# Optimization experiments

Measured on AMD Instinct MI355X. Metric: run time of the kernel, lower is better.

Reference implementation:

```python
"""One inference step of a hybrid decoder layer stack (Hymba-style parallel head groups).

Each layer: x + W_o [ GLA_heads(RMSNorm(x)) ; ConformerConv_groups(RMSNorm(x)) ]  (one combined input
projection whose columns are partitioned between the two mixers, one output projection), then
x + SwiGLU(RMSNorm(x)).  A final RMSNorm ends the trunk.

Inputs:
  x_prompt   (BATCH, SEQ, D_MODEL)         new sequences, positions 0..SEQ-1
  x_sample   (DEC_BATCH, DEC_SEQ, D_MODEL) new tokens at positions PAST_LEN..PAST_LEN+DEC_SEQ-1
  state_gla  (DEPTH, DEC_BATCH, N_HEADS_A, HEAD_K, HEAD_V)  GLA recurrent matrix state
  state_conv (DEPTH, DEC_BATCH, CONV_W-1, D_CONV)           last CONV_W-1 GLU outputs (depthwise conv input)
  weights (leading DEPTH axis except norm_final)
Outputs (tuple):
  y_prompt          (BATCH, SEQ, D_MODEL)
  y_sample          (DEC_BATCH, DEC_SEQ, D_MODEL)
  new_gla_prompt    (DEPTH, BATCH, N_HEADS_A, HEAD_K, HEAD_V)
  new_conv_prompt   (DEPTH, BATCH, CONV_W-1, D_CONV)
  new_gla_sample    (DEPTH, DEC_BATCH, N_HEADS_A, HEAD_K, HEAD_V)
  new_conv_sample   (DEPTH, DEC_BATCH, CONV_W-1, D_CONV)
"""
import jax, jax.numpy as jnp
from jax import lax
import numpy as np

D_MODEL = 2048
BATCH = 4
SEQ = 2048
DEPTH = 1
DEC_BATCH = 128
DEC_SEQ = 1

D_MIX = D_MODEL
D_A = D_MIX // 2
D_CONV = D_MIX - D_A
N_HEADS_A = 4
HEAD_V = D_A // N_HEADS_A
D_K = D_A // 2
HEAD_K = D_K // N_HEADS_A
GATE_RANK = 16
GATE_NORM = 16.0
CHUNK = 16
CONV_W = 31
D_FF = ((8 * D_MODEL // 3 + 255) // 256) * 256
IN_SIZES = (D_K, D_K, D_A, GATE_RANK, D_A, 2 * D_CONV)
IN_COLS = sum(IN_SIZES)
IN_SPLITS = tuple(int(s) for s in np.cumsum(IN_SIZES)[:-1])
RMS_EPS = 1e-6
LN_EPS = 1e-5


def rmsnorm(x, g):
    xf = x.astype(jnp.float32)
    y = xf * lax.rsqrt(jnp.mean(xf * xf, axis=-1, keepdims=True) + RMS_EPS)
    return (y * g.astype(jnp.float32)).astype(x.dtype)


def layernorm(x, g, b):
    xf = x.astype(jnp.float32)
    mu = jnp.mean(xf, axis=-1, keepdims=True)
    xc = xf - mu
    y = xc * lax.rsqrt(jnp.mean(xc * xc, axis=-1, keepdims=True) + LN_EPS)
    return (y * g.astype(jnp.float32) + b.astype(jnp.float32)).astype(x.dtype)


def gla_recurrence(q, k, v, log_a, s0):
    """Per-token gated linear attention S_t = diag(a_t) S_{t-1} + k_t^T v_t, o_t = q_t S_t,
    evaluated in chunks of CHUNK tokens (exact per-token causality inside each chunk).
    q,k,log_a: (B,T,H,DK); v: (B,T,H,DV); s0: (B,H,DK,DV). Returns o (B,T,H,DV) f32, S (B,H,DK,DV) f32."""
    B, T, H, DK = q.shape
    DV = v.shape[-1]
    n = -(-T // CHUNK)
    pad = n * CHUNK - T
    padf = lambda a: jnp.pad(a.astype(jnp.float32), ((0, 0), (0, pad), (0, 0), (0, 0)))
    to_chunks = lambda a: padf(a).reshape(B, n, CHUNK, H, a.shape[-1]).transpose(1, 0, 3, 2, 4)
    qc, kc, vc, gc = to_chunks(q), to_chunks(k), to_chunks(v), to_chunks(log_a)
    causal = jnp.tril(jnp.ones((CHUNK, CHUNK), dtype=bool))[:, :, None]

    def step(S, inp):
        qi, ki, vi, gi = inp
        b = jnp.cumsum(gi, axis=-2)
        diff = b[..., :, None, :] - b[..., None, :, :]
        decay = jnp.exp(jnp.where(causal, diff, -jnp.inf))
        A = jnp.einsum('bhid,bhjd,bhijd->bhij', qi, ki, decay)
        o = jnp.einsum('bhij,bhjv->bhiv', A, vi) + jnp.einsum('bhid,bhdv->bhiv', qi * jnp.exp(b), S)
        b_last = b[..., -1:, :]
        S = jnp.exp(b_last[..., 0, :])[..., None] * S + jnp.einsum(
            'bhjd,bhjv->bhdv', ki * jnp.exp(b_last - b), vi)
        return S, o

    S, o = lax.scan(step, s0.astype(jnp.float32), (qc, kc, vc, gc))
    o = o.transpose(1, 0, 3, 2, 4).reshape(B, n * CHUNK, H, DV)[:, :T]
    return o, S


def causal_depthwise_conv(u, buf, w, b):
    """u: (B,T,C) new rows; buf: (B,CONV_W-1,C) previous rows; w: (CONV_W,C); b: (C,)."""
    full = jnp.concatenate([buf.astype(u.dtype), u], axis=1)
    y = lax.conv_general_dilated(
        full, w.astype(u.dtype)[:, None, :], window_strides=(1,), padding='VALID',
        dimension_numbers=('NWC', 'WIO', 'NWC'), feature_group_count=u.shape[-1])
    return y + b.astype(u.dtype), full[:, -(CONV_W - 1):]


def hybrid_layer(x, s_gla, s_conv, norm_mix, w_in, w_gate_up, b_gate, gla_norm,
                 conv_w, conv_b, conv_ln_g, conv_ln_b, w_out, norm_ffn, w_ffn_in, w_ffn_out):
    B, T, _ = x.shape
    h = rmsnorm(x, norm_mix)
    z = h @ w_in
    q, k, v, g_lr, g_out, u = jnp.split(z, IN_SPLITS, axis=-1)
    q = q.reshape(B, T, N_HEADS_A, HEAD_K) * (HEAD_K ** -0.5)
    k = k.reshape(B, T, N_HEADS_A, HEAD_K)
    v = v.reshape(B, T, N_HEADS_A, HEAD_V)
    gate_logit = (g_lr @ w_gate_up + b_gate).astype(jnp.float32)
    log_a = (jax.nn.log_sigmoid(gate_logit) / GATE_NORM).reshape(B, T, N_HEADS_A, HEAD_K)
    o, S_new = gla_recurrence(q, k, v, log_a, s_gla)
    o = rmsnorm(o, gla_norm) * jax.nn.silu(g_out.reshape(B, T, N_HEADS_A, HEAD_V).astype(jnp.float32))
    o_a = o.reshape(B, T, D_A).astype(x.dtype)
    ua, ug = jnp.split(u, 2, axis=-1)
    glu = ua * jax.nn.sigmoid(ug)
    c, conv_buf_new = causal_depthwise_conv(glu, s_conv, conv_w, conv_b)
    c = jax.nn.silu(layernorm(c, conv_ln_g, conv_ln_b))
    x = x + jnp.concatenate([o_a, c], axis=-1) @ w_out
    hf = rmsnorm(x, norm_ffn) @ w_ffn_in
    f_gate, f_up = jnp.split(hf, 2, axis=-1)
    x = x + (jax.nn.silu(f_gate) * f_up) @ w_ffn_out
    return x, S_new.astype(x.dtype), conv_buf_new.astype(x.dtype)


def setup_inputs(seed: int = 0) -> dict:
    key = jax.random.key(seed)
    ks = jax.random.split(key, 20)
    nrm = lambda k, shape, s: jax.random.normal(k, shape, jnp.float32) * s
    return {
        "x_prompt": nrm(ks[0], (BATCH, SEQ, D_MODEL), 1.0),
        "x_sample": nrm(ks[1], (DEC_BATCH, DEC_SEQ, D_MODEL), 1.0),
        "state_gla": nrm(ks[2], (DEPTH, DEC_BATCH, N_HEADS_A, HEAD_K, HEAD_V), 0.5),
        "state_conv": nrm(ks[3], (DEPTH, DEC_BATCH, CONV_W - 1, D_CONV), 0.5),
        "norm_mix": 1.0 + nrm(ks[4], (DEPTH, D_MODEL), 0.02),
        "w_in": nrm(ks[5], (DEPTH, D_MODEL, IN_COLS), D_MODEL ** -0.5),
        "w_gate_up": nrm(ks[6], (DEPTH, GATE_RANK, D_K), GATE_RANK ** -0.5),
        "b_gate": nrm(ks[7], (DEPTH, D_K), 0.1),
        "gla_norm": 1.0 + nrm(ks[8], (DEPTH, HEAD_V), 0.02),
        "conv_w": nrm(ks[9], (DEPTH, CONV_W, D_CONV), CONV_W ** -0.5),
        "conv_b": nrm(ks[10], (DEPTH, D_CONV), 0.01),
        "conv_ln_g": 1.0 + nrm(ks[11], (DEPTH, D_CONV), 0.02),
        "conv_ln_b": nrm(ks[12], (DEPTH, D_CONV), 0.01),
        "w_out": nrm(ks[13], (DEPTH, D_MIX, D_MODEL), D_MIX ** -0.5),
        "norm_ffn": 1.0 + nrm(ks[14], (DEPTH, D_MODEL), 0.02),
        "w_ffn_in": nrm(ks[15], (DEPTH, D_MODEL, 2 * D_FF), D_MODEL ** -0.5),
        "w_ffn_out": nrm(ks[16], (DEPTH, D_FF, D_MODEL), D_FF ** -0.5),
        "norm_final": 1.0 + nrm(ks[17], (D_MODEL,), 0.02),
    }


def reference(x_prompt, x_sample, state_gla, state_conv, norm_mix, w_in, w_gate_up, b_gate,
              gla_norm, conv_w, conv_b, conv_ln_g, conv_ln_b, w_out, norm_ffn, w_ffn_in,
              w_ffn_out, norm_final):
    yp, ys = x_prompt, x_sample
    bp = x_prompt.shape[0]
    gla_p, conv_p, gla_s, conv_s = [], [], [], []
    for l in range(DEPTH):
        params = (norm_mix[l], w_in[l], w_gate_up[l], b_gate[l], gla_norm[l], conv_w[l], conv_b[l],
                  conv_ln_g[l], conv_ln_b[l], w_out[l], norm_ffn[l], w_ffn_in[l], w_ffn_out[l])
        s0 = jnp.zeros((bp, N_HEADS_A, HEAD_K, HEAD_V), jnp.float32)
        c0 = jnp.zeros((bp, CONV_W - 1, D_CONV), x_prompt.dtype)
        yp, sp, cp = hybrid_layer(yp, s0, c0, *params)
        ys, ss, cs = hybrid_layer(ys, state_gla[l], state_conv[l], *params)
        gla_p.append(sp)
        conv_p.append(cp)
        gla_s.append(ss)
        conv_s.append(cs)
    yp = rmsnorm(yp, norm_final)
    ys = rmsnorm(ys, norm_final)
    return (yp, ys, jnp.stack(gla_p), jnp.stack(conv_p), jnp.stack(gla_s), jnp.stack(conv_s))
```

## Files before the change

### kernel.hip

```cpp
#include <hip/hip_runtime.h>
#include <cstdio>
#include <cstdint>
constexpr int PG8_DUMMY = 0;
namespace pg8 {
#define PG8_LAS __attribute__((address_space(3)))
typedef unsigned short bf16_t;
typedef short bf16x8 __attribute__((ext_vector_type(8)));
typedef float f32x4 __attribute__((ext_vector_type(4)));
typedef unsigned u32x4 __attribute__((ext_vector_type(4)));
constexpr int BM = 256, BK = 64, HALF = 128, HTB = HALF * BK * 2  , STAGE_BYTES = 8 * HTB, NXCD = 8, WGM = 8;

__host__ __device__ __forceinline__ int lds_byte(int r, int c) { const int st = (r >> 4) * 2 + (c >> 5), rr = r & 15, cc = c & 31, ob = rr * 64 + cc * 2; return st * 1024 + (ob ^ (((ob >> 9) & 1) << 5)); }
__host__ __device__ __forceinline__ void stage_rc(int b, int& R, int& C) { const int st = b / 1024, sb = b % 1024, swz = sb ^ (((sb >> 9) & 1) << 5); R = (st >> 1) * 16 + swz / 64; C = (st & 1) * 32 + (swz % 64) / 2; }
__host__ __device__ __forceinline__ int perm32(int rho) { const int n = rho >> 4, i = rho & 15; return 8 * (i >> 2) + 4 * n + (i & 3); }

struct Unit { int pm, pn, k0, nk, mode, slot; };
struct Gemm { const bf16_t* A; const bf16_t* Bt; int M, N, K; };

struct StaticOrder {
    static constexpr bool SK = false;
    int nM, nN, nwg, G, c;
    __host__ __device__ __forceinline__ void init(int M, int N, int G_, int c_) { nM = M / BM; nN = N / BM; nwg = nM * nN; G = G_; c = c_; }
    __host__ __device__ __forceinline__ bool next(int i, Unit& u) const {
        const long L = (long)i * G + c; const bool ok = L < nwg;
// ... 336 lines not shown
    }
    __syncthreads();
}
struct Args { const float* in[18]; float* out; unsigned char* ws; int ph_lo, ph_hi; };
#define P_xp (A.in[0])
#define P_xs (A.in[1])
#define P_sgla (A.in[2])
#define P_sconv (A.in[3])
#define P_norm_mix (A.in[4])
#define P_w_in (A.in[5])
#define P_wgu (A.in[6])
#define P_bgate (A.in[7])
#define P_gla_norm (A.in[8])
#define P_conv_w (A.in[9])
#define P_conv_b (A.in[10])
#define P_ln_g (A.in[11])
#define P_ln_b (A.in[12])
#define P_w_out (A.in[13])
#define P_norm_ffn (A.in[14])
#define P_w_ffn_in (A.in[15])
#define P_w_ffn_out (A.in[16])
#define P_norm_final (A.in[17])
#define P_W1t ((bf16*)(A.ws + WS_W1))
#define P_W2t ((bf16*)(A.ws + WS_W2))
#define P_W3t ((bf16*)(A.ws + WS_W3))
#define P_W4t ((bf16*)(A.ws + WS_W4))
#define P_H ((bf16*)(A.ws + WS_H))
#define P_Z ((bf16*)(A.ws + WS_Z))
#define P_MIX ((bf16*)(A.ws + WS_MIX))
#define P_HID ((bf16*)(A.ws + WS_HID))
#define P_QT ((bf16*)(A.ws + WS_QT))
#define P_KH ((bf16*)(A.ws + WS_KH))
#define P_VT ((bf16*)(A.ws + WS_VT))
#define P_out (A.out)
#define P_O32 ((float*)((unsigned char*)A.out + DO_O32))
#define P_AM ((bf16*)((unsigned char*)A.out + DO_AM))
#define P_DCb ((float*)((unsigned char*)A.out + DO_DC))

struct Frame {
    LAS unsigned char* lds;
    volatile LAS unsigned* MISC;
    gu32* ctl;
    int tid, lane, wave, vcu, G;
};
__device__ __forceinline__ float wave_sum(float v) {
#pragma unroll
    for (int o = 1; o < 64; o <<= 1) v += __shfl_xor(v, o);
    return v;
}
__device__ __forceinline__ float dot4(f32x4 a, f32x4 b) { return (a.x * b.x + a.y * b.y) + (a.z * b.z + a.w * b.w); }

template <int MAP> __device__ __forceinline__ int srccol(int n) {
    if (MAP == 1) return n < 2048 ? n : (n < 5120 ? n + 16 : (n < 5136 ? n - 3072 : -1));
    if (MAP == 3) { const int t = n >> 8, r = n & 255; return r < 128 ? 128 * t + r : DFF + 128 * t + (r - 128); }
    return n;
}
template <int MAP> __device__ __forceinline__ void p0_transpose_item(const float* W, int K, int Nsrc, int Ndst, bf16* WT, LAS float* scr, int item, int lane) {
    const int nblk = Ndst / 32, kb = item / nblk, nb = item % nblk, k0 = 64 * kb, n0 = 32 * nb;
    const int sc = srccol<MAP>(n0 + (lane & 31));
    const float* src = W + (size_t)k0 * Nsrc + (sc >= 0 ? sc : 0);
#pragma unroll 8
    for (int i = 0; i < 32; ++i) { const int kk = 2 * i + (lane >> 5); const float v = src[(size_t)kk * Nsrc]; scr[kk * 33 + (lane & 31)] = sc >= 0 ? v : 0.f; }
    LDS_WAIT(); asm volatile("" ::: "memory");
    const int c = lane & 7;
#pragma unroll
    for (int j = 0; j < 4; ++j) { const int n = (lane >> 3) + 8 * j; const LAS float* s = scr + (8 * c) * 33 + n;
        v4u o; o.x = pk2(s[0 * 33], s[1 * 33]); o.y = pk2(s[2 * 33], s[3 * 33]); o.z = pk2(s[4 * 33], s[5 * 33]); o.w = pk2(s[6 * 33], s[7 * 33]);
        *(GAS v4u*)(WT + (size_t)(n0 + n) * K + k0 + 8 * c) = o; }
    LDS_WAIT(); asm volatile("" ::: "memory");
}
__device__ __forceinline__ void rms_row_to_bf16(const float* xrow, const float* gain, bf16* orow, int lane, const float* part = nullptr, int ns = 0, size_t pstride = 0, float* xout = nullptr) {
    const GAS f32x4* xr = (const GAS f32x4*)xrow + lane; const GAS f32x4* gr = (const GAS f32x4*)gain + lane;
    f32x4 v[8]; float s = 0.f;
#pragma unroll
    for (int j = 0; j < 8; ++j) v[j] = xr[64 * j];
    for (int k = 0; k < ns; ++k) { const GAS f32x4* pr = (const GAS f32x4*)(part + (size_t)k * pstride) + lane;
#pragma unroll
        for (int j = 0; j < 8; ++j) v[j] += pr[64 * j]; }
    if (xout) { GAS f32x4* xo = (GAS f32x4*)xout + lane;
#pragma unroll
        for (int j = 0; j < 8; ++j) xo[64 * j] = v[j]; }
#pragma unroll
    for (int j = 0; j < 8; ++j) s += dot4(v[j], v[j]);
    const float rstd = 1.0f / sqrtf(wave_sum(s) * (1.f / DM) + RMS_EPS);
    GAS v2u* o8 = (GAS v2u*)orow + lane;
#pragma unroll
    for (int j = 0; j < 8; ++j) { const f32x4 g = gr[64 * j]; v2u o; o.x = pk2(v[j].x * rstd * g.x, v[j].y * rstd * g.y); o.y = pk2(v[j].z * rstd * g.z, v[j].w * rstd * g.w); o8[64 * j] = o; }
}
__device__ __forceinline__ void rms_row_inplace(float* xrow, const float* gain, int lane, const float* part = nullptr, int ns = 0, size_t pstride = 0) {
    GAS f32x4* xr = (GAS f32x4*)xrow + lane; const GAS f32x4* gr = (const GAS f32x4*)gain + lane;
    f32x4 v[8]; float s = 0.f;
#pragma unroll
    for (int j = 0; j < 8; ++j) v[j] = xr[64 * j];
    for (int k = 0; k < ns; ++k) { const GAS f32x4* pr = (const GAS f32x4*)(part + (size_t)k * pstride) + lane;
#pragma unroll
        for (int j = 0; j < 8; ++j) v[j] += pr[64 * j]; }
#pragma unroll
    for (int j = 0; j < 8; ++j) s += dot4(v[j], v[j]);
    const float rstd = 1.0f / sqrtf(wave_sum(s) * (1.f / DM) + RMS_EPS);
#pragma unroll
    for (int j = 0; j < 8; ++j) { const f32x4 g = gr[64 * j]; xr[64 * j] = v[j] * rstd * g; }
}
__device__ __forceinline__ void p0_prologue(Frame& F, const Args& A) {
    LAS float* scr = (LAS float*)(F.lds + RING_OFF + F.wave * 16384);
    const int gw = F.vcu * NWAVES + F.wave, NGW = F.G * NWAVES;
    constexpr int I_1 = (DM / 64) * (N1P / 32), I_2 = (DM / 64) * (DM / 32), I_3 = (DM / 64) * (2 * DFF / 32), I_4 = (DFF / 64) * (DM / 32);
    constexpr int NITEMS = I_1 + I_2 + I_3 + I_4;
    for (int it = gw; it < NITEMS; it += NGW) {
        int r = it;
        if (r < I_1) { p0_transpose_item<1>(P_w_in, DM, N1, N1P, P_W1t, scr, r, F.lane); continue; } r -= I_1;
        if (r < I_2) { p0_transpose_item<0>(P_w_out, DM, DM, DM, P_W2t, scr, r, F.lane); continue; } r -= I_2;
        if (r < I_3) { p0_transpose_item<3>(P_w_ffn_in, DM, 2 * DFF, 2 * DFF, P_W3t, scr, r, F.lane); continue; } r -= I_3;
        p0_transpose_item<0>(P_w_ffn_out, DFF, DM, DM, P_W4t, scr, r, F.lane);
    }
    for (int m = gw; m < MPAD; m += NGW) {
        if (m < MR) rms_row_to_bf16(m < MP ? P_xp + (size_t)m * DM : P_xs + (size_t)(m - MP) * DM, P_norm_mix, P_H + (size_t)m * DM, F.lane);
        else { GAS v4u* o = (GAS v4u*)(P_H + (size_t)m * DM) + F.lane;
#pragma unroll
            for (int j = 0; j < 4; ++j) o[64 * j] = (v4u){0u, 0u, 0u, 0u}; }
    }
}

__device__ __forceinline__ void gla_prep_unit(Frame& F, const Args& A, int bh, int c) {
    const int tid = F.tid, b = bh >> 2, h = bh & 3, row0 = b * SEQ + c * CH;
    LAS float* GL = (LAS float*)(F.lds + RING_OFF);
    LAS float* BL = (LAS float*)(F.lds + RING_OFF + 4608);
    LAS bf16* QS = (LAS bf16*)(F.lds + RING_OFF + 8192);
    LAS bf16* KS = (LAS bf16*)(F.lds + RING_OFF + 25600);
    LAS bf16* VR = (LAS bf16*)(F.lds + RING_OFF + 43008);
    const size_t uc = (size_t)bh * NCH + c;
    const bf16* Zc = P_Z + (size_t)row0 * N1P;
    {
        v4u pq[2], pk[2], pv[4];
#pragma unroll
        for (int k = 0; k < 2; ++k) { const int p = tid + 512 * k, i = p >> 4, ch = p & 15;
            pq[k] = *(const GAS v4u*)(Zc + (size_t)i * N1P + ZQ + h * HK + 8 * ch); pk[k] = *(const GAS v4u*)(Zc + (size_t)i * N1P + ZK + h * HK + 8 * ch); }
#pragma unroll
        for (int k = 0; k < 4; ++k) { const int p = tid + 512 * k, i = p >> 5, ch = p & 31; pv[k] = *(const GAS v4u*)(Zc + (size_t)i * N1P + ZV + h * HV + 8 * ch); }
        v4u pg = (v4u){0u, 0u, 0u, 0u};
        if (tid < 128) pg = *(const GAS v4u*)(Zc + (size_t)(tid >> 1) * N1P + ZGL + 8 * (tid & 1));
#pragma unroll
        for (int k = 0; k < 2; ++k) { const int p = tid + 512 * k, i = p >> 4, ch = p & 15; *(LAS v4u*)(QS + i * 136 + 8 * ch) = pq[k]; *(LAS v4u*)(KS + i * 136 + 8 * ch) = pk[k]; }
#pragma unroll
        for (int k = 0; k < 4; ++k) { const int p = tid + 512 * k, i = p >> 5, ch = p & 31; *(LAS v4u*)(VR + i * 264 + 8 * ch) = pv[k]; }
        if (tid < 128) { LAS float* gp = GL + (tid >> 1) * 17 + 8 * (tid & 1);
            gp[0] = bflo(pg.x); gp[1] = bfhi(pg.x); gp[2] = bflo(pg.y); gp[3] = bfhi(pg.y); gp[4] = bflo(pg.z); gp[5] = bfhi(pg.z); gp[6] = bflo(pg.w); gp[7] = bfhi(pg.w); }
    }
    const int d = tid & 127, g = tid >> 7;
    float wg[16];
#pragma unroll
    for (int r = 0; r < 16; ++r) wg[r] = P_wgu[r * DK + h * HK + d];
    const float bg = P_bgate[h * HK + d];
    __syncthreads();
    float bcum[16]; float run = 0.f;
#pragma unroll
    for (int ii = 0; ii < 16; ++ii) { const int i = g * 16 + ii; float x = bg;
#pragma unroll
        for (int r = 0; r < 16; ++r) x += GL[i * 17 + r] * wg[r];
        run += logsigmoid_f(x) * (1.0f / 16.0f); bcum[ii] = run; }
    BL[g * 128 + d] = run;
    __syncthreads();
    float off = 0.f, tot = 0.f;
#pragma unroll
    for (int gg = 0; gg < 4; ++gg) { const float t = BL[gg * 128 + d]; off += (gg < g) ? t : 0.f; tot += t; }
    const float scale = 0.08838834764831845f;
    unsigned khw[8];
#pragma unroll
    for (int ii = 0; ii < 16; ++ii) { const int i = g * 16 + ii; const float bb = bcum[ii] + off;
        const float q = bf2f(QS[i * 136 + d]) * scale * __expf(bb);
        const float kv = bf2f(KS[i * 136 + d]);
        const unsigned qb = f2bf(q), ktb = f2bf(kv * __expf(-bb)), khb = f2bf(kv * __expf(tot - bb));
        QS[i * 136 + d] = (bf16)qb; KS[i * 136 + d] = (bf16)ktb;
        if (ii & 1) khw[ii >> 1] |= khb << 16; else khw[ii >> 1] = khb; }
    { GAS v4u* kp = (GAS v4u*)(P_KH + (uc * 128 + d) * 64 + g * 16);
      kp[0] = (v4u){khw[0], khw[1], khw[2], khw[3]}; kp[1] = (v4u){khw[4], khw[5], khw[6], khw[7]}; }
    if (g == 0) P_DCb[uc * 128 + d] = __expf(tot);
    { const int n = tid & 255, jh = tid >> 8; unsigned vw[16];
#pragma unroll
      for (int jj = 0; jj < 32; ++jj) { const unsigned v = VR[(32 * jh + jj) * 264 + n];
          if (jj & 1) vw[jj >> 1] |= v << 16; else vw[jj >> 1] = v; }
      GAS v4u* vp = (GAS v4u*)(P_VT + (uc * 256 + n) * 64 + 32 * jh);
#pragma unroll
      for (int k = 0; k < 4; ++k) vp[k] = (v4u){vw[4 * k], vw[4 * k + 1], vw[4 * k + 2], vw[4 * k + 3]}; }
    __syncthreads();
    {
#pragma unroll
        for (int k = 0; k < 2; ++k) { const int p = tid + 512 * k, i = p >> 4, s = (p >> 2) & 3, fq = p & 3;
            const v2u lo = *(const LAS v2u*)(QS + i * 136 + 32 * s + 4 * fq), hi = *(const LAS v2u*)(QS + i * 136 + 32 * s + 16 + 4 * fq);
            *(GAS v4u*)(P_QT + (uc * 64 + i) * 128 + 32 * s + 8 * fq) = (v4u){lo.x, lo.y, hi.x, hi.y}; }
    }
    { const int fr = F.lane & 15, fq = F.lane >> 4;
#pragma unroll
      for (int tt = 0; tt < 2; ++tt) { const int id = 2 * F.wave + tt, it = id >> 2, jt = id & 3;
          f32x4 acc = (f32x4){0.f, 0.f, 0.f, 0.f};
          if (jt <= it) {
#pragma unroll
              for (int s = 0; s < 4; ++s) { const bf16x8 a = *(const LAS bf16x8*)(KS + (jt * 16 + fr) * 136 + 32 * s + 8 * fq); const bf16x8 bq = *(const LAS bf16x8*)(QS + (it * 16 + fr) * 136 + 32 * s + 8 * fq);
                  acc = __builtin_amdgcn_mfma_f32_16x16x32_bf16(a, bq, acc, 0, 0, 0); } }
          const int i = it * 16 + fr, j0 = jt * 16 + 4 * fq;
#pragma unroll
          for (int r = 0; r < 4; ++r) if (j0 + r > i) acc[r] = 0.f;
          v2u o; o.x = pk2(acc[0], acc[1]); o.y = pk2(acc[2], acc[3]);
          *(GAS v2u*)(P_AM + (uc * 64 + i) * 64 + j0) = o; } }
    __syncthreads();
}
__device__ __forceinline__ void ln_silu_row(const LAS float* cs, const float* lng, const float* lnb, bf16* orow, int lane) {
    f32x4 x[4]; float s = 0.f;
#pragma unroll
    for (int j = 0; j < 4; ++j) { x[j] = *(const LAS f32x4*)(cs + 256 * j + 4 * lane); s += (x[j].x + x[j].y) + (x[j].z + x[j].w); }
    const float mean = wave_sum(s) * (1.f / DC_); float q = 0.f;
#pragma unroll
    for (int j = 0; j < 4; ++j) { x[j] = x[j] - mean; q += dot4(x[j], x[j]); }
    const float rstd = 1.0f / sqrtf(wave_sum(q) * (1.f / DC_) + LN_EPS);
#pragma unroll
    for (int j = 0; j < 4; ++j) { const f32x4 g = *(const GAS f32x4*)(lng + 256 * j + 4 * lane), bb = *(const GAS f32x4*)(lnb + 256 * j + 4 * lane);
        const f32x4 y = x[j] * rstd * g + bb; v2u o; o.x = pk2(silu_f(y.x), silu_f(y.y)); o.y = pk2(silu_f(y.z), silu_f(y.w));
        *(GAS v2u*)(orow + 256 * j + 4 * lane) = o; }
}
__device__ __forceinline__ void conv_prompt_unit(Frame& F, const Args& A, int b, int tb) {
    LAS float* CS = (LAS float*)(F.lds + RING_OFF);
    const int t0 = tb * 16, c = 2 * F.tid;
    f32x2 wt[31];
#pragma unroll
    for (int w = 0; w < 31; ++w) wt[w] = *(const GAS f32x2*)(P_conv_w + w * DC_ + c);
    const f32x2 bias = *(const GAS f32x2*)(P_conv_b + c);
    f32x2 acc[16];
#pragma unroll
    for (int tt = 0; tt < 16; ++tt) acc[tt] = bias;
#pragma unroll
    for (int r = 0; r < 46; ++r) { const int t = t0 - 30 + r, tc = t < 0 ? 0 : t; const bf16* zr = P_Z + (size_t)(b * SEQ + tc) * N1P;
        const unsigned ua = *(const GAS unsigned*)(zr + ZUA + c), ug = *(const GAS unsigned*)(zr + ZUG + c);
        const float m = t >= 0 ? 1.f : 0.f;
        f32x2 g; g.x = m * bflo(ua) * sigmoid_f(bflo(ug)); g.y = m * bfhi(ua) * sigmoid_f(bfhi(ug));
#pragma unroll
        for (int tt = 0; tt < 16; ++tt) { if (r - tt >= 0 && r - tt < 31) acc[tt] += g * wt[(r - tt >= 0 && r - tt < 31) ? r - tt : 0]; }
        if ((r & 3) == 3) { asm volatile("" ::: "memory"); __builtin_amdgcn_sched_barrier(0); }
    }
#pragma unroll
    for (int tt = 0; tt < 16; ++tt) *(LAS f32x2*)(CS + tt * 1024 + c) = acc[tt];
    __syncthreads();
#pragma unroll
    for (int k = 0; k < 2; ++k) { const int tt = 2 * F.wave + k; ln_silu_row(CS + tt * 1024, P_ln_g, P_ln_b, P_MIX + (size_t)(b * SEQ + t0 + tt) * DM + DA, F.lane); }
    __syncthreads();
}
__device__ __forceinline__ void conv_state_prompt_row(Frame& F, const Args& A, int b, int rr) {
    const bf16* zr = P_Z + (size_t)(b * SEQ + SEQ - 30 + rr) * N1P; float* orow = P_out + O_CP + ((size_t)b * 30 + rr) * DC_;
#pragma unroll
    for (int j = 0; j < 4; ++j) { const int c = 256 * j + 4 * F.lane; const v2u ua = *(const GAS v2u*)(zr + ZUA + c), ug = *(const GAS v2u*)(zr + ZUG + c);
        f32x4 g; g.x = bflo(ua.x) * sigmoid_f(bflo(ug.x)); g.y = bfhi(ua.x) * sigmoid_f(bfhi(ug.x)); g.z = bflo(ua.y) * sigmoid_f(bflo(ug.y)); g.w = bfhi(ua.y) * sigmoid_f(bfhi(ug.y));
        *(GAS f32x4*)(orow + c) = g; }
}
__device__ __forceinline__ void conv_sample_unit(Frame& F, const Args& A, int b) {
    LAS float* CS = (LAS float*)(F.lds + RING_OFF);
    const bf16* zr = P_Z + (size_t)(MP + b) * N1P;
    const int c = 2 * F.tid;
    f32x2 acc = *(const GAS f32x2*)(P_conv_b + c);
    f32x2 hv[30];
#pragma unroll
    for (int w = 0; w < 30; ++w) hv[w] = *(const GAS f32x2*)(P_sconv + ((size_t)b * 30 + w) * DC_ + c);
    const unsigned ua = *(const GAS unsigned*)(zr + ZUA + c), ug = *(const GAS unsigned*)(zr + ZUG + c);
#pragma unroll
    for (int w = 0; w < 30; ++w) { acc += hv[w] * *(const GAS f32x2*)(P_conv_w + w * DC_ + c); if (w >= 1) *(GAS f32x2*)(P_out + O_CS + ((size_t)b * 30 + (w - 1)) * DC_ + c) = hv[w]; }
    f32x2 gl; gl.x = bflo(ua) * sigmoid_f(bflo(ug)); gl.y = bfhi(ua) * sigmoid_f(bfhi(ug));
    acc += gl * *(const GAS f32x2*)(P_conv_w + 30 * DC_ + c);
    *(GAS f32x2*)(P_out + O_CS + ((size_t)b * 30 + 29) * DC_ + c) = gl;
    *(LAS f32x2*)(CS + c) = acc;
    __syncthreads();
    if (F.wave == 0) ln_silu_row(CS, P_ln_g, P_ln_b, P_MIX + (size_t)(MP + b) * DM + DA, F.lane);
    __syncthreads();
}
__device__ __forceinline__ void gla_sample_item(Frame& F, const Args& A, int item) {
    const int b = item >> 2, h = item & 3, tid = F.tid;
    LAS float* AD = (LAS float*)(F.lds + RING_OFF);
    LAS float* KD = AD + 128; LAS float* QD = AD + 256; LAS float* VD = AD + 384;
    LAS float* OP = AD + 640;
    const bf16* zr = P_Z + (size_t)(MP + b) * N1P;
    const int n4 = 4 * F.lane;
    const float* Sin = P_sgla + (size_t)(b * NH + h) * HK * HV; float* Sout = P_out + O_GS + (size_t)(b * NH + h) * HK * HV;
    f32x4 s[16];
#pragma unroll
    for (int dd = 0; dd < 16; ++dd) s[dd] = *(const GAS f32x4*)(Sin + (size_t)(16 * F.wave + dd) * HV + n4);
    if (tid < 128) { const int d = tid; float x = P_bgate[h * HK + d];
#pragma unroll
        for (int r = 0; r < 16; ++r) x += bf2f(zr[ZGL + r]) * P_wgu[r * DK + h * HK + d];
        AD[d] = __expf(logsigmoid_f(x) * (1.0f / 16.0f)); KD[d] = bf2f(zr[ZK + h * HK + d]); QD[d] = bf2f(zr[ZQ + h * HK + d]) * 0.08838834764831845f; }
    else if (tid < 384) { const int n = tid - 128; VD[n] = bf2f(zr[ZV + h * HV + n]); }
    __syncthreads();
    const f32x4 v4 = *(const LAS f32x4*)(VD + n4);
    f32x4 oacc = (f32x4){0.f, 0.f, 0.f, 0.f};
#pragma unroll
    for (int dd = 0; dd < 16; ++dd) { const int d = 16 * F.wave + dd;
        const f32x4 sn = s[dd] * AD[d] + v4 * KD[d]; *(GAS f32x4*)(Sout + (size_t)d * HV + n4) = sn; oacc += sn * QD[d]; }
    *(LAS f32x4*)(OP + F.wave * 256 + n4) = oacc;
    __syncthreads();
    if (F.wave == 0) { f32x4 o4 = (f32x4){0.f, 0.f, 0.f, 0.f};
#pragma unroll
        for (int w = 0; w < 8; ++w) o4 += *(const LAS f32x4*)(OP + w * 256 + n4);
        const float rstd = 1.0f / sqrtf(wave_sum(dot4(o4, o4)) * (1.f / HV) + RMS_EPS);
        const f32x4 gn = *(const GAS f32x4*)(P_gla_norm + n4); const v2u go = *(const GAS v2u*)(zr + ZGO + h * HV + n4);
        v2u o; o.x = pk2(o4.x * rstd * gn.x * silu_f(bflo(go.x)), o4.y * rstd * gn.y * silu_f(bfhi(go.x))); o.y = pk2(o4.z * rstd * gn.z * silu_f(bflo(go.y)), o4.w * rstd * gn.w * silu_f(bfhi(go.y)));
        *(GAS v2u*)(P_MIX + (size_t)(MP + b) * DM + h * HV + n4) = o; }
    __syncthreads();
}
__device__ __forceinline__ void gla_seq_item(Frame& F, const Args& A, int item) {
    const int bh = item >> 4, n0 = (item & 15) * 16, b = bh >> 2, h = bh & 3, fr = F.lane & 15, fq = F.lane >> 4;
    f32x4 S[8];
#pragma unroll
    for (int dt = 0; dt < 8; ++dt) S[dt] = (f32x4){0.f, 0.f, 0.f, 0.f};
#pragma unroll 1
    for (int c = 0; c < NCH; ++c) {
        const size_t uc = (size_t)bh * NCH + c;
        const bf16* AMc = P_AM + uc * 64 * 64; const bf16* VTc = P_VT + uc * 256 * 64; const bf16* QTc = P_QT + uc * 64 * 128; const bf16* KHc = P_KH + uc * 128 * 64; const float* DCc = P_DCb + uc * 128;
        bf16x8 vt[2];
#pragma unroll
        for (int ks = 0; ks < 2; ++ks) vt[ks] = *(const GAS bf16x8*)(VTc + (n0 + fr) * 64 + 32 * ks + 8 * fq);
        f32x4 o[4];
#pragma unroll
        for (int m = 0; m < 4; ++m) { o[m] = (f32x4){0.f, 0.f, 0.f, 0.f};
#pragma unroll
            for (int ks = 0; ks < 2; ++ks) { const bf16x8 a = *(const GAS bf16x8*)(AMc + (16 * m + fr) * 64 + 32 * ks + 8 * fq); o[m] = __builtin_amdgcn_mfma_f32_16x16x32_bf16(a, vt[ks], o[m], 0, 0, 0); } }
        bf16x8 sb[4];
#pragma unroll
        for (int s = 0; s < 4; ++s) { v4u w; w.x = pk2(S[2 * s][0], S[2 * s][1]); w.y = pk2(S[2 * s][2], S[2 * s][3]); w.z = pk2(S[2 * s + 1][0], S[2 * s + 1][1]); w.w = pk2(S[2 * s + 1][2], S[2 * s + 1][3]); sb[s] = __builtin_bit_cast(bf16x8, w); }
#pragma unroll
        for (int m = 0; m < 4; ++m)
#pragma unroll
            for (int s = 0; s < 4; ++s) { const bf16x8 a = *(const GAS bf16x8*)(QTc + (16 * m + fr) * 128 + 32 * s + 8 * fq); o[m] = __builtin_amdgcn_mfma_f32_16x16x32_bf16(a, sb[s], o[m], 0, 0, 0); }
#pragma unroll
        for (int m = 0; m < 4; ++m)
#pragma unroll
            for (int r = 0; r < 4; ++r) P_O32[(size_t)(b * SEQ + c * CH + 16 * m + 4 * fq + r) * DA + h * HV + n0 + fr] = o[m][r];
#pragma unroll
        for (int dt = 0; dt < 8; ++dt) { const f32x4 dc = *(const GAS f32x4*)(DCc + 16 * dt + 4 * fq); S[dt] = S[dt] * dc;
#pragma unroll
            for (int ks = 0; ks < 2; ++ks) { const bf16x8 a = *(const GAS bf16x8*)(KHc + (16 * dt + fr) * 64 + 32 * ks + 8 * fq); S[dt] = __builtin_amdgcn_mfma_f32_16x16x32_bf16(a, vt[ks], S[dt], 0, 0, 0); } }
    }
#pragma unroll
    for (int dt = 0; dt < 8; ++dt)
#pragma unroll
        for (int r = 0; r < 4; ++r) P_out[O_GP + ((size_t)bh * HK + 16 * dt + 4 * fq + r) * HV + n0 + fr] = S[dt][r];
}
__device__ __forceinline__ void gla_onorm_item(Frame& F, const Args& A, int row, int h) {
    const int n4 = 4 * F.lane;
    const f32x4 o4 = *(const GAS f32x4*)(P_O32 + (size_t)row * DA + h * HV + n4);
    const float rstd = 1.0f / sqrtf(wave_sum(dot4(o4, o4)) * (1.f / HV) + RMS_EPS);
    const f32x4 gn = *(const GAS f32x4*)(P_gla_norm + n4); const v2u go = *(const GAS v2u*)(P_Z + (size_t)row * N1P + ZGO + h * HV + n4);
    v2u o; o.x = pk2(o4.x * rstd * gn.x * silu_f(bflo(go.x)), o4.y * rstd * gn.y * silu_f(bfhi(go.x))); o.y = pk2(o4.z * rstd * gn.z * silu_f(bflo(go.y)), o4.w * rstd * gn.w * silu_f(bfhi(go.y)));
    *(GAS v2u*)(P_MIX + (size_t)row * DM + h * HV + n4) = o;
}
constexpr int NKP2 = 2, NKP4 = 4;

#ifndef MK_N_LAUNCHES
#define MK_N_LAUNCHES 1
#endif
constexpr int N_PHASES = 10;
constexpr int N_LAUNCHES = MK_N_LAUNCHES;
__global__ void __launch_bounds__(NWAVES * 64, 2) hymba_fwd(Args args) {
    extern __shared__ __attribute__((aligned(16))) unsigned char lds[];
    Frame F;
    F.lds = (LAS unsigned char*)lds;
    F.MISC = (volatile LAS unsigned*)(F.lds + MISC_OFF);
    F.tid = threadIdx.x; F.lane = F.tid & 63; F.wave = __builtin_amdgcn_readfirstlane(F.tid >> 6);
    F.G = gridDim.x; { const int bx = blockIdx.x; F.vcu = (F.G % 8 == 0) ? (bx % 8) * (F.G / 8) + bx / 8 : bx; }
    const Args& A = args;
    F.ctl = (gu32*)(args.ws + WS_CTL);
    for (int u = F.tid; u < (LDS_BYTES - LDSCTL_OFF) / 4; u += NWAVES * 64) ((LAS unsigned*)(F.lds + LDSCTL_OFF))[u] = 0u;
    __syncthreads();
    XcdBarrier bar; bar.bar = (unsigned*)(F.ctl + CW_BAR); bar.x = 0; bar.st = nullptr;
    if (N_LAUNCHES == 1) bar = xcd_barrier_post((unsigned*)(F.ctl + CW_BAR), F.MISC + 8);
    const int lo = args.ph_lo, hi = args.ph_hi;
#ifndef REP_MASK
#define REP_MASK 0
#endif
#define REPS(k) (((REP_MASK >> (k)) & 1) ? 2 : 1)
#ifndef P2A_REP
#define P2A_REP 0
#endif
#ifndef P2A_MASK
#define P2A_MASK 15
#endif
#ifndef PH_MASK
#define PH_MASK 0x3ff
#endif
#define IN(k) (((PH_MASK >> (k)) & 1) && lo <= (k) && (k) < hi)
#define SEAM(k) do { if (IN(k) && IN((k) + 1)) xcd_barrier(bar); } while (0)
    const int gw = F.vcu * NWAVES + F.wave, NGW = F.G * NWAVES;

    if (IN(0)) for (int rep_ = 0; rep_ < REPS(0); ++rep_) { p0_prologue(F, A); }
    SEAM(0);
    if (IN(1)) for (int rep_ = 0; rep_ < REPS(1); ++rep_) {
        pg8::Gemm g{P_H, P_W1t, MPAD, N1P, DM}; pg8::StaticOrder S; S.init(MPAD, N1P, F.G, (int)blockIdx.x);
        pg8::EpiStoreBf16 E{P_Z, N1P};
        pg8::gemm_phase<pg8::EpiStoreBf16, pg8::StaticOrder, true, true>(F.lds + RING_OFF, g, S, E);
    }
    SEAM(1);
    if (IN(2)) for (int rep_ = 0; rep_ < REPS(2); ++rep_) {
        constexpr int U_PREP = NB * NH * NCH, U_CONVP = NB * (SEQ / 16), U_CONVS = MS, U_GLAS = MS * NH;
        for (int q_ = 0; q_ < ((P2A_REP & 1) ? 2 : 1); ++q_) if (P2A_MASK & 1) { for (int r = F.vcu; r < U_GLAS; r += F.G) gla_sample_item(F, A, r); }
        for (int q_ = 0; q_ < ((P2A_REP & 2) ? 2 : 1); ++q_) if (P2A_MASK & 2) { for (int r = F.vcu; r < U_PREP; r += F.G) gla_prep_unit(F, A, r / NCH, r % NCH); }
        for (int q_ = 0; q_ < ((P2A_REP & 4) ? 2 : 1); ++q_) if (P2A_MASK & 4) { for (int r = F.vcu; r < U_CONVP; r += F.G) conv_prompt_unit(F, A, r / (SEQ / 16), r % (SEQ / 16)); }
        { const int gw2 = F.vcu * NWAVES + F.wave; for (int r = gw2; r < NB * 30; r += F.G * NWAVES) conv_state_prompt_row(F, A, r / 30, r % 30); }
        for (int q_ = 0; q_ < ((P2A_REP & 8) ? 2 : 1); ++q_) if (P2A_MASK & 8) { for (int r = F.G - 1 - F.vcu; r < U_CONVS; r += F.G) conv_sample_unit(F, A, r); }
    }
    SEAM(2);
    if (IN(3)) for (int rep_ = 0; rep_ < REPS(3); ++rep_) {
        if (F.wave == 0) { for (int it = F.vcu; it < NB * NH * 16; it += F.G) gla_seq_item(F, A, it); }
    }
    SEAM(3);
    if (IN(4)) for (int rep_ = 0; rep_ < REPS(4); ++rep_) { for (int it = gw; it < MP * NH; it += NGW) gla_onorm_item(F, A, it >> 2, it & 3); }
    SEAM(4);
    if (IN(5)) for (int rep_ = 0; rep_ < REPS(5); ++rep_) {
        pg8::Gemm g{P_MIX, P_W2t, MPAD, DM, DM}; pg8::TailSplitOrder S; S.init_ts(MP, DM, DM, F.G, (int)blockIdx.x, NKP2);
        pg8::EpiResF32 E{P_xp, P_xs, P_out, DM, MP, MP, (float*)(A.ws + WS_SK2)};
        pg8::gemm_phase<pg8::EpiResF32, pg8::TailSplitOrder, true, true>(F.lds + RING_OFF, g, S, E);
    }
    SEAM(5);
    if (IN(6)) for (int rep_ = 0; rep_ < REPS(6); ++rep_) { for (int m = gw; m < MR; m += NGW) {
        if (m < MP) rms_row_to_bf16(P_out + (size_t)m * DM, P_norm_ffn, P_H + (size_t)m * DM, F.lane);
        else rms_row_to_bf16(P_xs + (size_t)(m - MP) * DM, P_norm_ffn, P_H + (size_t)m * DM, F.lane, (const float*)(A.ws + WS_SK2) + (size_t)(m - MP) * DM, (DM / 64) / NKP2, (size_t)128 * DM, P_out + (size_t)m * DM); } }
    SEAM(6);
    if (IN(7)) for (int rep_ = 0; rep_ < REPS(7); ++rep_) {
        pg8::Gemm g{P_H, P_W3t, MPAD, 2 * DFF, DM}; pg8::StaticOrder S; S.init(MPAD, 2 * DFF, F.G, (int)blockIdx.x);
        pg8::EpiSwiglu E{P_HID, DFF};
        pg8::gemm_phase<pg8::EpiSwiglu, pg8::StaticOrder, true, true>(F.lds + RING_OFF, g, S, E);
    }
    SEAM(7);
    if (IN(8)) for (int rep_ = 0; rep_ < REPS(8); ++rep_) {
        pg8::Gemm g{P_HID, P_W4t, MPAD, DM, DFF}; pg8::TailSplitOrder S; S.init_ts(MP, DM, DFF, F.G, (int)blockIdx.x, NKP4);
        pg8::EpiResF32 E{P_out, P_out, P_out, DM, MP, MP, (float*)(A.ws + WS_SK4)};
        pg8::gemm_phase<pg8::EpiResF32, pg8::TailSplitOrder, true, true>(F.lds + RING_OFF, g, S, E);
    }
    SEAM(8);
    if (IN(9)) for (int rep_ = 0; rep_ < REPS(9); ++rep_) { for (int m = gw; m < MR; m += NGW) {
        if (m < MP) rms_row_inplace(P_out + (size_t)m * DM, P_norm_final, F.lane);
        else rms_row_inplace(P_out + (size_t)m * DM, P_norm_final, F.lane, (const float*)(A.ws + WS_SK4) + (size_t)(m - MP) * DM, (DFF / 64) / NKP4, (size_t)128 * DM); } }
#undef IN
#undef SEAM
}

extern "C" void kernel_launch(void* const* d_in, const int* in_sizes, int n_in, void* d_out, int out_size, void* d_ws, size_t ws_size, hipStream_t stream) {
    static int grid = 0;
    if (grid == 0) {
        if (n_in != 18 || in_sizes[0] != MP * DM || (size_t)out_size != O_END || ws_size < WS_END) {
            fprintf(stderr, "kernel_launch: shape mismatch: n_in %d in0 %d out %d ws %zu (need %zu); nothing launched\n", n_in, n_in > 0 ? in_sizes[0] : -1, out_size, ws_size, (size_t)WS_END); grid = -1; return; }
        int dev = 0, cus = 0, per_cu = 0;
        if (hipGetDevice(&dev) != hipSuccess || hipDeviceGetAttribute(&cus, hipDeviceAttributeMultiprocessorCount, dev) != hipSuccess) { grid = -1; return; }
        if (hipFuncSetAttribute((const void*)hymba_fwd, hipFuncAttributeMaxDynamicSharedMemorySize, LDS_BYTES) != hipSuccess) { fprintf(stderr, "kernel_launch: hipFuncSetAttribute failed\n"); grid = -1; return; }
        if (hipOccupancyMaxActiveBlocksPerMultiprocessor(&per_cu, (const void*)hymba_fwd, NWAVES * 64, LDS_BYTES) != hipSuccess || per_cu < 1)
            fprintf(stderr, "kernel_launch: note: occupancy query reports %d workgroups per CU\n", per_cu);
        (void)hipGetLastError();
        grid = cus;
    }
    if (grid < 0) return;
    if (N_LAUNCHES == 1) { if (hipMemsetAsync((char*)d_ws + WS_CTL, 0, CTL_ZERO_BYTES, stream) != hipSuccess) return; }
    Args a{};
    for (int i = 0; i < 18; ++i) a.in[i] = (const float*)d_in[i];
    a.out = (float*)d_out; a.ws = (unsigned char*)d_ws;
    for (int li = 0; li < N_LAUNCHES; ++li) {
        a.ph_lo = (N_LAUNCHES == 1) ? 0 : li; a.ph_hi = (N_LAUNCHES == 1) ? N_PHASES : li + 1;
        hipLaunchKernelGGL(hymba_fwd, dim3(grid), dim3(NWAVES * 64), LDS_BYTES, stream, a);
        const hipError_t le = hipPeekAtLastError();
        if (le != hipSuccess) { fprintf(stderr, "kernel_launch: launch %d failed: %s\n", li, hipGetErrorName(le)); break; }
    }
}
```

Measured before the change: 1.091 ms.

## Warp-specialize GLA chunk recurrence with LDS double-buffered loader waves

Replaces the single-wave-per-item GLA sequential scan, which read every chunk's operands straight from global memory, with a workgroup-level scheme. Six loader waves prefetch the next chunks' A-matrix, Q, K, V and decay tiles into padded, double-buffered LDS, while two compute waves run the MFMA recurrence on the current chunk. Work is regrouped so each block handles 32 value columns of one batch-head, and the output is written as packed f32x4. The aim is to hide global load latency on this serial phase and use all waves. The cost is fewer active blocks (NB*NH*8), extra barriers per chunk, and higher register and LDS pressure.

Measured after the change: 1.065 ms. 1.02x faster.

```diff
diff --git a/kernel.hip b/kernel.hip
--- a/kernel.hip
+++ b/kernel.hip
@@ -662,43 +662,82 @@
         *(GAS v2u*)(P_MIX + (size_t)(MP + b) * DM + h * HV + n4) = o; }
     __syncthreads();
 }
-__device__ __forceinline__ void gla_seq_item(Frame& F, const Args& A, int item) {
-    const int bh = item >> 4, n0 = (item & 15) * 16, b = bh >> 2, h = bh & 3, fr = F.lane & 15, fq = F.lane >> 4;
+constexpr int SQ_AM = 0, SQ_QT = 9216, SQ_KH = 26624, SQ_VT = 45056, SQ_DC = 49664, SQ_BUF = 50176, SQ_NP = 2848, SQ_LT = 384;
+__device__ __forceinline__ void seq_issue(v4u (&R)[8], const bf16* AMc, const bf16* QTc, const bf16* KHc, const bf16* VTc, const float* DCc, int lt) {
+#pragma unroll
+    for (int k = 0; k < 8; ++k) { const int P = lt + SQ_LT * k; const bf16* src = AMc;
+        if (P < 512) src = AMc + (P >> 3) * 64 + (P & 7) * 8;
+        else if (P < 1536) { const int q = P - 512; src = QTc + (q >> 4) * 128 + (q & 15) * 8; }
+        else if (P < 2560) { const int q = P - 1536; src = KHc + (q >> 3) * 64 + (q & 7) * 8; }
+        else if (P < 2816) { const int q = P - 2560; src = VTc + (q >> 3) * 64 + (q & 7) * 8; }
+        else if (P < SQ_NP) { const int q = P - 2816; src = (const bf16*)DCc + q * 8; }
+        R[k] = *(const GAS v4u*)src; }
+}
+__device__ __forceinline__ void seq_stash(const v4u (&R)[8], LAS unsigned char* buf, int lt) {
+#pragma unroll
+    for (int k = 0; k < 8; ++k) { const int P = lt + SQ_LT * k; int dst = 0;
+        if (P < 512) dst = SQ_AM + (P >> 3) * 144 + (P & 7) * 16;
+        else if (P < 1536) { const int q = P - 512; dst = SQ_QT + (q >> 4) * 272 + (q & 15) * 16; }
+        else if (P < 2560) { const int q = P - 1536; dst = SQ_KH + (q >> 3) * 144 + (q & 7) * 16; }
+        else if (P < 2816) { const int q = P - 2560; dst = SQ_VT + (q >> 3) * 144 + (q & 7) * 16; }
+        else { const int q = P - 2816; dst = SQ_DC + q * 16; }
+        if (P < SQ_NP) *(LAS v4u*)(buf + dst) = R[k]; }
+}
+__device__ __forceinline__ void gla_seq_wg(Frame& F, const Args& A, int item) {
+    const int bh = item >> 3, grp = item & 7, b = bh >> 2, h = bh & 3, fr = F.lane & 15, fq = F.lane >> 4;
+    LAS unsigned char* lds0 = F.lds + RING_OFF;
+    const bool loader = F.wave >= 2; const int lt = F.tid - 128;
+    const size_t uc0 = (size_t)bh * NCH;
+    const bf16* AM0 = P_AM + uc0 * 64 * 64; const bf16* QT0 = P_QT + uc0 * 64 * 128; const bf16* KH0 = P_KH + uc0 * 128 * 64; const bf16* VT0 = P_VT + uc0 * 256 * 64 + (size_t)(grp * 32) * 64; const float* DC0 = P_DCb + uc0 * 128;
+    v4u RA[8], RB[8];
     f32x4 S[8];
 #pragma unroll
     for (int dt = 0; dt < 8; ++dt) S[dt] = (f32x4){0.f, 0.f, 0.f, 0.f};
+#define SEQ_ISSUE(R, CC) do { const size_t o_ = (size_t)(CC); seq_issue(R, AM0 + o_ * 64 * 64, QT0 + o_ * 64 * 128, KH0 + o_ * 128 * 64, VT0 + o_ * 256 * 64, DC0 + o_ * 128, lt); } while (0)
+    if (loader) { SEQ_ISSUE(RA, 0); SEQ_ISSUE(RB, 1); seq_stash(RA, lds0, lt); SEQ_ISSUE(RA, 2); }
+    __syncthreads();
+    const int n0 = grp * 32 + 16 * F.wave;
+#define SEQ_COMPUTE(CC) do { \
+            const LAS unsigned char* buf = lds0 + ((CC) & 1) * SQ_BUF; \
+            bf16x8 vt[2]; \
+_Pragma("unroll") \
+            for (int ks = 0; ks < 2; ++ks) vt[ks] = *(const LAS bf16x8*)(buf + SQ_VT + (16 * F.wave + fr) * 144 + (32 * ks + 8 * fq) * 2); \
+            f32x4 o[4]; \
+_Pragma("unroll") \
+            for (int m = 0; m < 4; ++m) { o[m] = (f32x4){0.f, 0.f, 0.f, 0.f}; \
+_Pragma("unroll") \
+                for (int ks = 0; ks < 2; ++ks) { const bf16x8 a = *(const LAS bf16x8*)(buf + SQ_AM + (16 * m + fr) * 144 + (32 * ks + 8 * fq) * 2); o[m] = __builtin_amdgcn_mfma_f32_16x16x32_bf16(vt[ks], a, o[m], 0, 0, 0); } } \
+            bf16x8 sb[4]; \
+_Pragma("unroll") \
+            for (int s = 0; s < 4; ++s) { v4u w; w.x = pk2(S[2 * s][0], S[2 * s][1]); w.y = pk2(S[2 * s][2], S[2 * s][3]); w.z = pk2(S[2 * s + 1][0], S[2 * s + 1][1]); w.w = pk2(S[2 * s + 1][2], S[2 * s + 1][3]); sb[s] = __builtin_bit_cast(bf16x8, w); } \
+_Pragma("unroll") \
+            for (int m = 0; m < 4; ++m) \
+_Pragma("unroll") \
+                for (int s = 0; s < 4; ++s) { const bf16x8 a = *(const LAS bf16x8*)(buf + SQ_QT + (16 * m + fr) * 272 + (32 * s + 8 * fq) * 2); o[m] = __builtin_amdgcn_mfma_f32_16x16x32_bf16(sb[s], a, o[m], 0, 0, 0); } \
+_Pragma("unroll") \
+            for (int m = 0; m < 4; ++m) *(GAS f32x4*)(P_O32 + (size_t)(b * SEQ + (CC) * CH + 16 * m + fr) * DA + h * HV + n0 + 4 * fq) = o[m]; \
+_Pragma("unroll") \
+            for (int dt = 0; dt < 8; ++dt) { const f32x4 dc = *(const LAS f32x4*)(buf + SQ_DC + (16 * dt + 4 * fq) * 4); S[dt] = S[dt] * dc; \
+_Pragma("unroll") \
+                for (int ks = 0; ks < 2; ++ks) { const bf16x8 a = *(const LAS bf16x8*)(buf + SQ_KH + (16 * dt + fr) * 144 + (32 * ks + 8 * fq) * 2); S[dt] = __builtin_amdgcn_mfma_f32_16x16x32_bf16(a, vt[ks], S[dt], 0, 0, 0); } } \
+        } while (0)
 #pragma unroll 1
-    for (int c = 0; c < NCH; ++c) {
-        const size_t uc = (size_t)bh * NCH + c;
-        const bf16* AMc = P_AM + uc * 64 * 64; const bf16* VTc = P_VT + uc * 256 * 64; const bf16* QTc = P_QT + uc * 64 * 128; const bf16* KHc = P_KH + uc * 128 * 64; const float* DCc = P_DCb + uc * 128;
-        bf16x8 vt[2];
-#pragma unroll
-        for (int ks = 0; ks < 2; ++ks) vt[ks] = *(const GAS bf16x8*)(VTc + (n0 + fr) * 64 + 32 * ks + 8 * fq);
-        f32x4 o[4];
-#pragma unroll
-        for (int m = 0; m < 4; ++m) { o[m] = (f32x4){0.f, 0.f, 0.f, 0.f};
-#pragma unroll
-            for (int ks = 0; ks < 2; ++ks) { const bf16x8 a = *(const GAS bf16x8*)(AMc + (16 * m + fr) * 64 + 32 * ks + 8 * fq); o[m] = __builtin_amdgcn_mfma_f32_16x16x32_bf16(a, vt[ks], o[m], 0, 0, 0); } }
-        bf16x8 sb[4];
-#pragma unroll
-        for (int s = 0; s < 4; ++s) { v4u w; w.x = pk2(S[2 * s][0], S[2 * s][1]); w.y = pk2(S[2 * s][2], S[2 * s][3]); w.z = pk2(S[2 * s + 1][0], S[2 * s + 1][1]); w.w = pk2(S[2 * s + 1][2], S[2 * s + 1][3]); sb[s] = __builtin_bit_cast(bf16x8, w); }
-#pragma unroll
-        for (int m = 0; m < 4; ++m)
-#pragma unroll
-            for (int s = 0; s < 4; ++s) { const bf16x8 a = *(const GAS bf16x8*)(QTc + (16 * m + fr) * 128 + 32 * s + 8 * fq); o[m] = __builtin_amdgcn_mfma_f32_16x16x32_bf16(a, sb[s], o[m], 0, 0, 0); }
-#pragma unroll
-        for (int m = 0; m < 4; ++m)
-#pragma unroll
-            for (int r = 0; r < 4; ++r) P_O32[(size_t)(b * SEQ + c * CH + 16 * m + 4 * fq + r) * DA + h * HV + n0 + fr] = o[m][r];
-#pragma unroll
-        for (int dt = 0; dt < 8; ++dt) { const f32x4 dc = *(const GAS f32x4*)(DCc + 16 * dt + 4 * fq); S[dt] = S[dt] * dc;
-#pragma unroll
-            for (int ks = 0; ks < 2; ++ks) { const bf16x8 a = *(const GAS bf16x8*)(KHc + (16 * dt + fr) * 64 + 32 * ks + 8 * fq); S[dt] = __builtin_amdgcn_mfma_f32_16x16x32_bf16(a, vt[ks], S[dt], 0, 0, 0); } }
-    }
-#pragma unroll
-    for (int dt = 0; dt < 8; ++dt)
-#pragma unroll
-        for (int r = 0; r < 4; ++r) P_out[O_GP + ((size_t)bh * HK + 16 * dt + 4 * fq + r) * HV + n0 + fr] = S[dt][r];
+    for (int c = 0; c < NCH; c += 2) {
+        if (loader) { seq_stash(RB, lds0 + SQ_BUF, lt); if (c + 3 < NCH) SEQ_ISSUE(RB, c + 3); }
+        else SEQ_COMPUTE(c);
+        __syncthreads();
+        if (loader) { if (c + 2 < NCH) seq_stash(RA, lds0, lt); if (c + 4 < NCH) SEQ_ISSUE(RA, c + 4); }
+        else SEQ_COMPUTE(c + 1);
+        __syncthreads();
+    }
+#undef SEQ_COMPUTE
+#undef SEQ_ISSUE
+    if (!loader) {
+#pragma unroll
+        for (int dt = 0; dt < 8; ++dt)
+#pragma unroll
+            for (int r = 0; r < 4; ++r) P_out[O_GP + ((size_t)bh * HK + 16 * dt + 4 * fq + r) * HV + n0 + fr] = S[dt][r];
+    }
 }
 __device__ __forceinline__ void gla_onorm_item(Frame& F, const Args& A, int row, int h) {
     const int n4 = 4 * F.lane;
@@ -764,7 +803,7 @@
     }
     SEAM(2);
     if (IN(3)) for (int rep_ = 0; rep_ < REPS(3); ++rep_) {
-        if (F.wave == 0) { for (int it = F.vcu; it < NB * NH * 16; it += F.G) gla_seq_item(F, A, it); }
+        { const int bx = (int)blockIdx.x; if (bx < NB * NH * 8) gla_seq_wg(F, A, (bx & 7) * (NB * NH) + (bx >> 3)); }
     }
     SEAM(3);
     if (IN(4)) for (int rep_ = 0; rep_ < REPS(4); ++rep_) { for (int it = gw; it < MP * NH; it += NGW) gla_onorm_item(F, A, it >> 2, it & 3); }
```
